# Kernel optimization log

Hardware: AMD Instinct MI355X
Metric: run time of the kernel (lower is better)

## Reference

```python
"""Hybrid YOCO-style decoder trunk: retention layers (A) followed by dilated sliding-window attention layers (B) that share one K/V.

Inputs:  x   (BATCH, SEQ, D_MODEL) residual stream
         mem (BATCH, 256, D_MODEL) fixed memory tokens
Output:  (BATCH, SEQ, D_MODEL)
Layers 0..N_A-1: RMSNorm -> one combined in-projection -> [multi-scale retention (chunkwise recurrent) | memory cross-attention],
  each branch multiplied by its own SiLU gate path, concatenated, one out-projection, residual add.
After the last A layer: RMSNorm + one projection -> K/V for the three dilation groups, shared by every B layer.
Layers N_A..DEPTH-1: RMSNorm -> one combined in-projection -> [dilated attention, three (window, dilation) head groups merged
  by their softmax denominators | memory cross-attention], SiLU gates, concatenation, one out-projection, residual add.
Final RMSNorm.
"""
import math
import jax, jax.numpy as jnp
from jax import lax

D_MODEL = 2048
BATCH = 4
SEQ = 4096
DEPTH = 4

N_A = DEPTH // 2
N_B = DEPTH - N_A
MEM_LEN = 256
RET_HEADS = 8
RET_DK = D_MODEL // 16
RET_DV = 2 * RET_DK
RET_CHUNK = 128
RET_THETA_BASE = 10000.0
DIL_CONFIG = ((128, 1), (512, 4), (2048, 16))
DIL_HEADS = 16
DIL_DH = D_MODEL // 16
DIL_BLOCK = 128
MEM_HEADS = 4
MEM_DH = D_MODEL // 8
EPS = 1e-6

RET_QK_W = RET_HEADS * RET_DK
RET_V_W = RET_HEADS * RET_DV
DIL_W = DIL_HEADS * DIL_DH
MEM_W = MEM_HEADS * MEM_DH
MIX_W_A = RET_V_W + MEM_W
MIX_W_B = DIL_W + MEM_W
IN_W_A = 2 * RET_QK_W + 2 * RET_V_W + 2 * MEM_W
IN_W_B = len(DIL_CONFIG) * DIL_W + DIL_W + 2 * MEM_W
KV_W = 2 * len(DIL_CONFIG) * DIL_W


def split_cols(a, widths):
    idx, acc = [], 0
    for w in widths[:-1]:
        acc += w
        idx.append(acc)
    return jnp.split(a, idx, axis=-1)


def rmsnorm(x, g):
    xf = x.astype(jnp.float32)
    y = xf * lax.rsqrt(jnp.mean(xf * xf, axis=-1, keepdims=True) + EPS) * g.astype(jnp.float32)
    return y.astype(x.dtype)


def rotary(t):
    S, half = t.shape[1], t.shape[-1] // 2
    inv = 1.0 / (RET_THETA_BASE ** jnp.linspace(0.0, 1.0, half, dtype=jnp.float32))
    ang = jnp.arange(S, dtype=jnp.float32)[:, None] * inv[None, :]
    cos = jnp.cos(ang)[None, :, None, :]
    sin = jnp.sin(ang)[None, :, None, :]
    tf = t.astype(jnp.float32)
    t1, t2 = tf[..., :half], tf[..., half:]
    return jnp.concatenate([t1 * cos - t2 * sin, t1 * sin + t2 * cos], axis=-1)


def retention(q, k, v):
    B, S, H, Dk = q.shape
    Dv = v.shape[-1]
    C = math.gcd(S, RET_CHUNK)
    N = S // C
    log_g = jnp.log1p(-(2.0 ** (-5.0 - jnp.arange(H, dtype=jnp.float32))))
    qc = q.reshape(B, N, C, H, Dk)
    kc = k.reshape(B, N, C, H, Dk)
    vc = v.astype(jnp.float32).reshape(B, N, C, H, Dv)
    pos = jnp.arange(C, dtype=jnp.float32)
    rel = pos[:, None] - pos[None, :]
    decay_in = jnp.where(rel >= 0, jnp.exp(jnp.maximum(rel, 0.0)[None] * log_g[:, None, None]), 0.0)
    xi = jnp.exp((pos[None, :] + 1.0) * log_g[:, None])
    zeta = jnp.exp((C - 1.0 - pos[None, :]) * log_g[:, None])
    g_chunk = jnp.exp(C * log_g)
    s = jnp.einsum('bnqhd,bnkhd->bnhqk', qc, kc) * decay_in[None, None]
    o_in = jnp.einsum('bnhqk,bnkhe->bnqhe', s, vc)
    U = jnp.einsum('bnkhd,hk,bnkhe->bnhde', kc, zeta, vc)

    def step(R, U_n):
        return g_chunk[None, :, None, None] * R + U_n, R

    _, R_prev = lax.scan(step, jnp.zeros_like(U[:, 0]), jnp.moveaxis(U, 1, 0))
    cross = jnp.einsum('bnqhd,nbhde->bnqhe', qc, R_prev) * xi.T[None, None, :, :, None]
    return (o_in + cross).reshape(B, S, H, Dv)


def memory_branch(mq, gate, mem_n, w_mem_kv):
    B, S, _ = mq.shape
    M = mem_n.shape[1]
    mk, mv = split_cols(mem_n @ w_mem_kv, [MEM_W, MEM_W])
    q = mq.reshape(B, S, MEM_HEADS, MEM_DH)
    k = mk.reshape(B, M, MEM_HEADS, MEM_DH)
    v = mv.reshape(B, M, MEM_HEADS, MEM_DH)
    s = jnp.einsum('bshd,bmhd->bhsm', q, k).astype(jnp.float32) * (MEM_DH ** -0.5)
    p = jax.nn.softmax(s, axis=-1)
    o = jnp.einsum('bhsm,bmhd->bshd', p.astype(v.dtype), v).reshape(B, S, MEM_W)
    return o * jax.nn.silu(gate)


def dilated_group(q, k, v, dil, span):
    B, S, H, D = q.shape
    n = S // dil
    Qb = math.gcd(n, DIL_BLOCK)
    nb = n // Qb

    def to_res(t):
        return t.reshape(B, n, dil, H, D).transpose(0, 2, 1, 3, 4)

    qr = to_res(q).reshape(B, dil, nb, Qb, H, D)
    pad = ((0, 0), (0, 0), (span, 0), (0, 0), (0, 0))
    kr = jnp.pad(to_res(k), pad)
    vr = jnp.pad(to_res(v), pad)
    idx = jnp.arange(nb)[:, None] * Qb + jnp.arange(Qb + span)[None, :]
    kb = kr[:, :, idx]
    vb = vr[:, :, idx]
    dist = jnp.arange(Qb)[:, None] + span - jnp.arange(Qb + span)[None, :]
    band = (dist >= 0) & (dist <= span)
    mask = band[None] & ((idx - span)[:, None, :] >= 0)
    s = jnp.einsum('bgnqhd,bgnkhd->bgnhqk', qr, kb).astype(jnp.float32) * (D ** -0.5)
    s = jnp.where(mask[None, None, :, None], s, -1e30)
    m = jnp.max(s, axis=-1, keepdims=True)
    p = jnp.exp(s - m)
    l = jnp.sum(p, axis=-1)
    o = jnp.einsum('bgnhqk,bgnkhd->bgnqhd', p, vb.astype(jnp.float32))
    o = o / jnp.transpose(l, (0, 1, 2, 4, 3))[..., None]
    lse = jnp.transpose(m[..., 0] + jnp.log(l), (0, 1, 2, 4, 3))
    o = o.reshape(B, dil, n, H, D).transpose(0, 2, 1, 3, 4).reshape(B, S, H, D)
    lse = lse.reshape(B, dil, n, H).transpose(0, 2, 1, 3).reshape(B, S, H)
    return o, lse


def retention_layer(x, g, w_in, w_mem_kv, w_out, mem_n):
    B, S, _ = x.shape
    h = rmsnorm(x, g)
    q, k, v, gate_r, mq, gate_m = split_cols(h @ w_in, [RET_QK_W, RET_QK_W, RET_V_W, RET_V_W, MEM_W, MEM_W])
    q = rotary(q.reshape(B, S, RET_HEADS, RET_DK))
    k = rotary(k.reshape(B, S, RET_HEADS, RET_DK)) * (RET_DK ** -0.5)
    o = retention(q, k, v.reshape(B, S, RET_HEADS, RET_DV))
    o = o * lax.rsqrt(jnp.mean(o * o, axis=-1, keepdims=True) + EPS)
    o_ret = o.reshape(B, S, RET_V_W).astype(x.dtype) * jax.nn.silu(gate_r)
    o_mem = memory_branch(mq, gate_m, mem_n, w_mem_kv)
    return x + jnp.concatenate([o_ret, o_mem], axis=-1) @ w_out


def shared_kv(x, g, w_kv):
    B, S, _ = x.shape
    parts = split_cols(rmsnorm(x, g) @ w_kv, [DIL_W] * (2 * len(DIL_CONFIG)))
    return [t.reshape(B, S, DIL_HEADS, DIL_DH) for t in parts]


def dilated_layer(x, g, w_in, w_mem_kv, w_out, mem_n, kv):
    B, S, _ = x.shape
    h = rmsnorm(x, g)
    n_g = len(DIL_CONFIG)
    parts = split_cols(h @ w_in, [DIL_W] * n_g + [DIL_W, MEM_W, MEM_W])
    gate_d, mq, gate_m = parts[n_g], parts[n_g + 1], parts[n_g + 2]
    outs, lses = [], []
    for gi, (window, dil) in enumerate(DIL_CONFIG):
        q = parts[gi].reshape(B, S, DIL_HEADS, DIL_DH)
        o, lse = dilated_group(q, kv[2 * gi], kv[2 * gi + 1], dil, window // dil)
        outs.append(o)
        lses.append(lse)
    alpha = jax.nn.softmax(jnp.stack(lses, axis=0), axis=0)
    o = jnp.sum(alpha[..., None] * jnp.stack(outs, axis=0), axis=0)
    o_dil = o.reshape(B, S, DIL_W).astype(x.dtype) * jax.nn.silu(gate_d)
    o_mem = memory_branch(mq, gate_m, mem_n, w_mem_kv)
    return x + jnp.concatenate([o_dil, o_mem], axis=-1) @ w_out


def setup_inputs(seed: int = 0) -> dict:
    key = jax.random.key(seed)
    ks = jax.random.split(key, 14)
    f32 = jnp.float32

    def w(k, shape, fan_in):
        return jax.random.normal(k, shape, f32) * (fan_in ** -0.5)

    def gain(k, shape):
        return 1.0 + 0.02 * jax.random.normal(k, shape, f32)

    return {
        "x": jax.random.normal(ks[0], (BATCH, SEQ, D_MODEL), f32),
        "mem": jax.random.normal(ks[1], (BATCH, MEM_LEN, D_MODEL), f32),
        "norm_a": gain(ks[2], (N_A, D_MODEL)),
        "w_in_a": w(ks[3], (N_A, D_MODEL, IN_W_A), D_MODEL),
        "w_out_a": w(ks[4], (N_A, MIX_W_A, D_MODEL), MIX_W_A),
        "norm_b": gain(ks[5], (N_B, D_MODEL)),
        "w_in_b": w(ks[6], (N_B, D_MODEL, IN_W_B), D_MODEL),
        "w_out_b": w(ks[7], (N_B, MIX_W_B, D_MODEL), MIX_W_B),
        "w_mem_kv": w(ks[8], (DEPTH, D_MODEL, 2 * MEM_W), D_MODEL),
        "mem_norm_g": gain(ks[9], (D_MODEL,)),
        "kv_norm_g": gain(ks[10], (D_MODEL,)),
        "w_kv": w(ks[11], (D_MODEL, KV_W), D_MODEL),
        "final_norm_g": gain(ks[12], (D_MODEL,)),
    }


def reference(x, mem, norm_a, w_in_a, w_out_a, norm_b, w_in_b, w_out_b, w_mem_kv, mem_norm_g, kv_norm_g, w_kv, final_norm_g):
    mem_n = rmsnorm(mem, mem_norm_g)
    kv = None
    for layer in range(DEPTH):
        if layer < N_A:
            x = retention_layer(x, norm_a[layer], w_in_a[layer], w_mem_kv[layer], w_out_a[layer], mem_n)
            if layer == N_A - 1:
                kv = shared_kv(x, kv_norm_g, w_kv)
        else:
            j = layer - N_A
            x = dilated_layer(x, norm_b[j], w_in_b[j], w_mem_kv[layer], w_out_b[j], mem_n, kv)
    return rmsnorm(x, final_norm_g)
```

## Files before the change

kernel.hip:

```cpp
#include <hip/hip_runtime.h>
#include <hip/hip_cooperative_groups.h>
#include <cstdio>
#include <cstdint>
namespace cg = cooperative_groups;

#ifndef MK_SPLIT
#define MK_SPLIT 0
#endif

#ifndef PROBE_GEMM
#define PROBE_GEMM 0
#endif
#ifndef PROBE_RET
#define PROBE_RET 0
#endif
#ifndef PROBE_ATTN
#define PROBE_ATTN 0
#endif
#define LAS __attribute__((address_space(3)))
#define DI __device__ __forceinline__
typedef unsigned short bf16_t;
typedef short bf16x8 __attribute__((ext_vector_type(8)));
typedef short s16x4 __attribute__((ext_vector_type(4)));
typedef float f32x4 __attribute__((ext_vector_type(4)));
typedef float f32x16 __attribute__((ext_vector_type(16)));
typedef unsigned u32x4 __attribute__((ext_vector_type(4)));
typedef unsigned u32x2 __attribute__((ext_vector_type(2)));
typedef __bf16 nbf16x2 __attribute__((ext_vector_type(2)));

constexpr int NT = 512;
constexpr int T_TOK = 16384, DM = 2048, SEQ = 4096;
constexpr int LDS_BYTES = 144 * 1024;
constexpr float EPS = 1e-6f;
constexpr float LOG2E = 1.4426950408889634f, LN2 = 0.6931471805599453f;

constexpr size_t MiB = 1048576;
constexpr size_t WS_KV   = 0;
constexpr size_t WS_PROJA = 0;
constexpr size_t WS_MIXA = 256 * MiB;
constexpr size_t WS_WMEMT = 352 * MiB;
constexpr size_t WS_P    = 384 * MiB;
constexpr size_t WS_HA   = 384 * MiB;
constexpr size_t WS_RPREV = 448 * MiB;
constexpr size_t WS_WKVT = 448 * MiB;
constexpr size_t WS_MEMN = 512 * MiB;
constexpr size_t WS_HB   = 544 * MiB;
constexpr size_t WS_WIN  = 576 * MiB;
constexpr size_t WS_WOUT = 616 * MiB;
constexpr size_t WS_MEMKV = 628 * MiB;
constexpr size_t WS_COS  = 644 * MiB;
constexpr size_t WS_SIN  = 645 * MiB;
constexpr size_t WS_LSE  = 646 * MiB;
constexpr size_t WS_BAR  = 648 * MiB;
constexpr size_t WS_END  = 648 * MiB + 16384;

DI unsigned pk2(float a, float b) { nbf16x2 v; v[0] = (__bf16)a; v[1] = (__bf16)b; return __builtin_bit_cast(unsigned, v); }
DI float bflo(unsigned u) { return __uint_as_float(u << 16); }
DI float bfhi(unsigned u) { return __uint_as_float(u & 0xffff0000u); }
DI float silu_f(float x) { return x / (1.f + __expf(-x)); }
DI int crow(int i, int h) { return (i & 3) + 8 * (i >> 2) + 4 * h; }
DI float wave_sum(float v) {
#pragma unroll
    for (int o = 32; o >= 1; o >>= 1) v += __shfl_xor(v, o);
    return v;
}
#define MFMA32(a, b, c) __builtin_amdgcn_mfma_f32_32x32x16_bf16((a), (b), (c), 0, 0, 0)
template <int S> DI bf16x8 pack8(const f32x16& x) {
    u32x4 p; p[0] = pk2(x[8 * S], x[8 * S + 1]); p[1] = pk2(x[8 * S + 2], x[8 * S + 3]); p[2] = pk2(x[8 * S + 4], x[8 * S + 5]); p[3] = pk2(x[8 * S + 6], x[8 * S + 7]);
    return __builtin_bit_cast(bf16x8, p);
}
DI bf16x8 tr_pair(LAS unsigned char* lo_p, LAS unsigned char* hi_p) {
    s16x4 lo = __builtin_amdgcn_ds_read_tr16_b64_v4i16((LAS s16x4*)lo_p);
    s16x4 hi = __builtin_amdgcn_ds_read_tr16_b64_v4i16((LAS s16x4*)hi_p);
    return __builtin_shufflevector(lo, hi, 0, 1, 2, 3, 4, 5, 6, 7);
}
DI f32x16 zero16() { f32x16 z; for (int i = 0; i < 16; ++i) z[i] = 0.f; return z; }

namespace pg8 {
constexpr int BM = 256, BK = 64, HALF = 128, HTB = HALF * BK * 2, STAGE_BYTES = 8 * HTB, NXCD = 8, WGM = 8;
DI int lds_byte(int r, int c) { const int st = (r >> 4) * 2 + (c >> 5), rr = r & 15, cc = c & 31, ob = rr * 64 + cc * 2; return st * 1024 + (ob ^ (((ob >> 9) & 1) << 5)); }
DI void stage_rc(int b, int& R, int& C) { const int st = b / 1024, sb = b % 1024, swz = sb ^ (((sb >> 9) & 1) << 5); R = (st >> 1) * 16 + swz / 64; C = (st & 1) * 32 + (swz % 64) / 2; }
DI int perm32(int rho) { const int n = rho >> 4, i = rho & 15; return 8 * (i >> 2) + 4 * n + (i & 3); }
struct Unit { int pm, pn; };
struct Gemm { const bf16_t* A; const bf16_t* Bt; int M, N, K, lda, dil; };
struct StaticOrder {
    int nM, nN, nwg, G, c;
    DI void init(int M, int N, int G_, int c_) { nM = M / BM; nN = N / BM; nwg = nM * nN; G = G_; c = c_; }
    DI bool next(int i, Unit& u) const {
        const long L = (long)i * G + c; if (L >= nwg) return false;
        int wgid = (int)L; { const int q = nwg / NXCD, r = nwg % NXCD, xcd = wgid % NXCD, off = wgid / NXCD; wgid = (xcd < r ? xcd * (q + 1) : r * (q + 1) + (xcd - r) * q) + off; }
        const int nig = WGM * nN, gid = wgid / nig, fm = gid * WGM, gsz = (nM - fm) < WGM ? (nM - fm) : WGM;
        u.pm = fm + ((wgid % nig) % gsz); u.pn = (wgid % nig) / gsz; return true;
    }
};
DI size_t arow0(int pm, int dil) {
    const int m0 = pm * BM; if (dil == 1) return (size_t)m0;
    const int b = m0 >> 12, rem = m0 & 4095, n = 4096 / dil, r = rem / n, i0 = rem % n;
    return (size_t)(b * 4096 + i0 * dil + r);
}
struct EpiBf16 {
    static constexpr bool PERM = true;
    bf16_t* O; int ldc; int hm; const float* ss; int dil;
    DI void operator()(const f32x4 (&acc)[2][2][4][2], const Unit& u, int wr, int wc, int fr, int fq) const {
        const int row0 = u.pm * BM + wr * 64 + fr, col0 = u.pn * BM + wc * 32 + 8 * fq;
#pragma unroll
        for (int ai = 0; ai < 2; ++ai)
#pragma unroll
            for (int m = 0; m < 4; ++m) { const int row = row0 + ai * HALF + m * 16;
#pragma unroll
                for (int bj = 0; bj < 2; ++bj) { const f32x4 v0 = acc[ai][bj][m][0], v1 = acc[ai][bj][m][1];
                    u32x4 w; w.x = pk2(v0[0], v0[1]); w.y = pk2(v0[2], v0[3]); w.z = pk2(v1[0], v1[1]); w.w = pk2(v1[2], v1[3]);
                    const int col = col0 + bj * HALF;
                    bf16_t* dst = hm ? O + ((size_t)(col >> 7) * T_TOK + row) * 128 + (col & 127) : O + (size_t)row * ldc + col;
                    *(u32x4*)dst = w; } }
    }
};
struct EpiRes {
    static constexpr bool PERM = true;
    const float* xin; float* xout;
    DI void operator()(const f32x4 (&acc)[2][2][4][2], const Unit& u, int wr, int wc, int fr, int fq) const {
        const int row0 = u.pm * BM + wr * 64 + fr, col0 = u.pn * BM + wc * 32 + 8 * fq;
#pragma unroll
        for (int ai = 0; ai < 2; ++ai)
#pragma unroll
            for (int m = 0; m < 4; ++m) { const size_t off = (size_t)(row0 + ai * HALF + m * 16) * DM + col0;
                f32x4 b[2][2];
#pragma unroll
                for (int bj = 0; bj < 2; ++bj)
#pragma unroll
                    for (int n = 0; n < 2; ++n) b[bj][n] = *(const f32x4*)(xin + off + bj * HALF + n * 4);
#pragma unroll
                for (int bj = 0; bj < 2; ++bj)
#pragma unroll
                    for (int n = 0; n < 2; ++n) *(f32x4*)(xout + off + bj * HALF + n * 4) = b[bj][n] + acc[ai][bj][m][n]; }
    }
};

template <class Epi>
DI void gemm_phase(LAS unsigned char* lds, const Gemm g, const StaticOrder& S, const Epi& E) {
    int tid = threadIdx.x;
    asm volatile("" : "+v"(tid)); __builtin_assume(tid >= 0 && tid < NT);
    const int wid = __builtin_amdgcn_readfirstlane(tid >> 6), lane = tid & 63, wr = wid >> 2, wc = wid & 3, fr = lane & 15, fq = lane >> 4;
    const int K = g.K, nt = K / BK;
    unsigned voffA[2], voffB[2];
#pragma unroll
    for (int i = 0; i < 2; ++i) { int R, C; stage_rc(tid * 16 + i * 8192, R, C); const int Rb = Epi::PERM ? ((R & ~31) + perm32(R & 31)) : R;
        voffA[i] = (unsigned)(R * g.dil * g.lda + C) * 2u; voffB[i] = (unsigned)(Rb * K + C) * 2u; }
    const size_t kstep = (size_t)(BK * 2);
    const size_t hstepA = (size_t)HALF * g.dil * g.lda * 2, hstepB = (size_t)HALF * K * 2, tstepB = 2 * hstepB;
    const unsigned ldsw = (unsigned)wid * 1024u;
    const int aoff = lds_byte(wr * 64 + fr, fq * 8), boff = lds_byte(wc * 32 + fr, fq * 8);
#define PG8_SA(b, h) (((b) * 2 + (h)) * HTB)
#define PG8_SB(b, h) ((4 + (b) * 2 + (h)) * HTB)
#define PG8_STAGE(bufoff, gbase, voff) do { _Pragma("unroll") for (int _i = 0; _i < 2; ++_i) \
        __builtin_amdgcn_global_load_lds((const unsigned*)((const char*)(gbase) + (voff)[_i]), (LAS unsigned*)(lds + (bufoff) + ldsw + _i * 8192), 16, 0, 0); } while (0)
#define PG8_LDA(dst, b, h) do { _Pragma("unroll") for (int m = 0; m < 4; ++m) _Pragma("unroll") for (int k = 0; k < 2; ++k) dst[m][k] = *(const LAS bf16x8*)(lds + PG8_SA(b, h) + aoff + m * 2048 + k * 1024); } while (0)
#define PG8_LDB(dst, b, h) do { _Pragma("unroll") for (int n = 0; n < 2; ++n) _Pragma("unroll") for (int k = 0; k < 2; ++k) dst[n][k] = *(const LAS bf16x8*)(lds + PG8_SB(b, h) + boff + n * 2048 + k * 1024); } while (0)
#define PG8_MMA(ai, bj, At, Bt) do { __builtin_amdgcn_s_setprio(1); _Pragma("unroll") for (int m = 0; m < 4; ++m) _Pragma("unroll") for (int n = 0; n < 2; ++n) _Pragma("unroll") for (int k = 0; k < 2; ++k) \
        acc[ai][bj][m][n] = __builtin_amdgcn_mfma_f32_16x16x32_bf16(Bt[n][k], At[m][k], acc[ai][bj][m][n], 0, 0, 0); __builtin_amdgcn_s_setprio(0); } while (0)
#define PG8_WAIT_V(n) asm volatile("s_waitcnt vmcnt(" #n ")" ::: "memory")
#define PG8_WAIT_L(n) asm volatile("s_waitcnt lgkmcnt(" #n ")" ::: "memory")
#define PG8_BAR __builtin_amdgcn_s_barrier()
#define PG8_SCHED __builtin_amdgcn_sched_barrier(0)
    Unit cur, nxt; int ui = 0;
    if (!S.next(0, cur)) return;
    f32x4 acc[2][2][4][2];
#pragma unroll
    for (int a = 0; a < 2; ++a)
#pragma unroll
        for (int b = 0; b < 2; ++b)
#pragma unroll
            for (int m = 0; m < 4; ++m)
#pragma unroll
                for (int n = 0; n < 2; ++n) acc[a][b][m][n] = (f32x4){0.f, 0.f, 0.f, 0.f};
    bf16x8 At[4][2], B0[2][2], B1[2][2];
    const char* cA = (const char*)g.A + arow0(cur.pm, g.dil) * (size_t)g.lda * 2; const char* cB = (const char*)g.Bt + (size_t)cur.pn * tstepB;
    PG8_STAGE(PG8_SB(0, 0), cB, voffB); PG8_STAGE(PG8_SB(0, 1), cB + hstepB, voffB); PG8_STAGE(PG8_SA(0, 0), cA, voffA); PG8_STAGE(PG8_SA(0, 1), cA + hstepA, voffA);
    if (wr == 1) PG8_BAR;
    PG8_WAIT_V(2); PG8_BAR;
    PG8_STAGE(PG8_SB(1, 0), cB + kstep, voffB); PG8_STAGE(PG8_SA(1, 0), cA + kstep, voffA); PG8_STAGE(PG8_SB(1, 1), cB + hstepB + kstep, voffB);
    PG8_WAIT_V(6); PG8_BAR;
    for (;;) {
        const bool has_next = S.next(ui + 1, nxt);
        const char* nA = has_next ? (const char*)g.A + arow0(nxt.pm, g.dil) * (size_t)g.lda * 2 : cA; const char* nB = has_next ? (const char*)g.Bt + (size_t)nxt.pn * tstepB : cB;
        for (int t = 0; t < nt; t += 2) {
            const bool last = (t == nt - 2);
            const char* a1 = cA + (size_t)(t + 1) * kstep;
            const char* a2 = last ? nA : cA + (size_t)(t + 2) * kstep; const char* b2 = last ? nB : cB + (size_t)(t + 2) * kstep;
            const char* a3 = a2 + kstep; const char* b3 = b2 + kstep;
            PG8_LDB(B0, 0, 0); PG8_LDB(B1, 0, 1); PG8_SCHED; PG8_LDA(At, 0, 0); PG8_STAGE(PG8_SA(1, 1), a1 + hstepA, voffA);
            PG8_WAIT_V(8); PG8_WAIT_L(0); PG8_BAR; PG8_MMA(0, 0, At, B0); PG8_MMA(0, 1, At, B1); PG8_BAR; PG8_SCHED;
            PG8_LDA(At, 0, 1); PG8_STAGE(PG8_SB(0, 0), b2, voffB); PG8_STAGE(PG8_SB(0, 1), b2 + hstepB, voffB); PG8_STAGE(PG8_SA(0, 0), a2, voffA);
            PG8_WAIT_V(8); PG8_WAIT_L(0); PG8_BAR; PG8_MMA(1, 0, At, B0); PG8_MMA(1, 1, At, B1); PG8_BAR; PG8_SCHED;
            PG8_LDB(B0, 1, 0); PG8_LDB(B1, 1, 1); PG8_SCHED; PG8_LDA(At, 1, 0); PG8_STAGE(PG8_SA(0, 1), a2 + hstepA, voffA);
            PG8_WAIT_V(8); PG8_WAIT_L(0); PG8_BAR; PG8_MMA(0, 0, At, B0); PG8_MMA(0, 1, At, B1); PG8_BAR; PG8_SCHED;
            PG8_LDA(At, 1, 1); PG8_STAGE(PG8_SB(1, 0), b3, voffB); PG8_STAGE(PG8_SB(1, 1), b3 + hstepB, voffB); PG8_STAGE(PG8_SA(1, 0), a3, voffA);
            PG8_WAIT_V(8); PG8_WAIT_L(0); PG8_BAR; PG8_MMA(1, 0, At, B0); PG8_MMA(1, 1, At, B1); PG8_BAR; PG8_SCHED;
        }
        if (wr == 0) PG8_BAR;
        E(acc, cur, wr, wc, fr, fq);
        if (!has_next) break;
#pragma unroll
        for (int a = 0; a < 2; ++a)
#pragma unroll
            for (int b = 0; b < 2; ++b)
#pragma unroll
                for (int m = 0; m < 4; ++m)
#pragma unroll
                    for (int n = 0; n < 2; ++n) acc[a][b][m][n] = (f32x4){0.f, 0.f, 0.f, 0.f};
        cur = nxt; cA = nA; cB = nB; ++ui;
        if (wr == 1) PG8_BAR;
    }
    PG8_WAIT_V(0);
    PG8_BAR;
#undef PG8_SA
#undef PG8_SB
#undef PG8_STAGE
#undef PG8_LDA
#undef PG8_LDB
#undef PG8_MMA
#undef PG8_WAIT_V
#undef PG8_WAIT_L
#undef PG8_BAR
#undef PG8_SCHED
}
}

template <int NCH, int CPR>
DI void load_rows(LAS unsigned char* dst, int dstride, const bf16_t* src, size_t ld, int zrows, int tid) {
    u32x4 v[NCH];
#pragma unroll
    for (int j = 0; j < NCH; ++j) { const int c = tid + NT * j, row = c / CPR, ch = c % CPR;
        v[j] = (u32x4){0u, 0u, 0u, 0u};
        if (row >= zrows) v[j] = *(const u32x4*)(src + (ptrdiff_t)row * (ptrdiff_t)ld + ch * 8); }
#pragma unroll
    for (int j = 0; j < NCH; ++j) { const int c = tid + NT * j, row = c / CPR, ch = c % CPR;
        *(LAS u32x4*)(dst + row * dstride + ch * 16) = v[j]; }
}
template <int NCH, int CPR>
DI void ld_issue(u32x4 (&v)[NCH], const bf16_t* src, size_t ld, int zrows, int tid) {
#pragma unroll
    for (int j = 0; j < NCH; ++j) { const int c = tid + NT * j, row = c / CPR, ch = c % CPR;
        v[j] = (u32x4){0u, 0u, 0u, 0u};
        if (row >= zrows) v[j] = *(const u32x4*)(src + (ptrdiff_t)row * (ptrdiff_t)ld + ch * 8); }
}
template <int NCH, int CPR>
DI void ld_commit(LAS unsigned char* dst, int dstride, const u32x4 (&v)[NCH], int tid) {
#pragma unroll
    for (int j = 0; j < NCH; ++j) { const int c = tid + NT * j, row = c / CPR, ch = c % CPR;
        *(LAS u32x4*)(dst + row * dstride + ch * 16) = v[j]; }
}
template <bool ZETA>
DI void load_rot(LAS unsigned char* dst, int dstride, const bf16_t* src, size_t ld, const float* cosT, const float* sinT, int pos0, float scale, float log2g, int tid) {
#pragma unroll
    for (int j = 0; j < 2; ++j) {
        const int c = tid + NT * j, row = c >> 3, ch = c & 7;
        const bf16_t* p = src + (size_t)row * ld + ch * 8;
        const u32x4 a = *(const u32x4*)p, b = *(const u32x4*)(p + 64);
        const float* cp = cosT + (size_t)(pos0 + row) * 64 + ch * 8; const float* sp = sinT + (size_t)(pos0 + row) * 64 + ch * 8;
        const f32x4 c0 = *(const f32x4*)cp, c1 = *(const f32x4*)(cp + 4), s0 = *(const f32x4*)sp, s1 = *(const f32x4*)(sp + 4);
        float f = scale; if (ZETA) f *= exp2f((float)(127 - row) * log2g);
        u32x4 o1, o2;
#pragma unroll
        for (int k = 0; k < 4; ++k) {
            const float x1a = bflo(a[k]), x1b = bfhi(a[k]), x2a = bflo(b[k]), x2b = bfhi(b[k]);
            const float ca = (k < 2) ? c0[2 * k] : c1[2 * k - 4], cb = (k < 2) ? c0[2 * k + 1] : c1[2 * k - 3];
            const float sa = (k < 2) ? s0[2 * k] : s1[2 * k - 4], sb = (k < 2) ? s0[2 * k + 1] : s1[2 * k - 3];
            o1[k] = pk2((x1a * ca - x2a * sa) * f, (x1b * cb - x2b * sb) * f);
            o2[k] = pk2((x1a * sa + x2a * ca) * f, (x1b * sb + x2b * cb) * f);
        }
        *(LAS u32x4*)(dst + row * dstride + ch * 16) = o1;
        *(LAS u32x4*)(dst + row * dstride + 128 + ch * 16) = o2;
    }
}

DI void transpose_seg(const float* W, int K, int N, int nsrc0, int ncols, bf16_t* WT, int drow0, LAS float* scr, int gw, int ngw, int lane) {
    const int nblk = ncols / 64, nitems = (K / 64) * nblk;
    const int kk4 = lane >> 4, c4 = (lane & 15) * 4, c = lane & 7, n8 = lane >> 3;
    for (int item = gw; item < nitems; item += ngw) {
        const int kb = item / nblk, nb = item % nblk, k0 = 64 * kb, n0 = 64 * nb;
        const float* src = W + (size_t)(k0 + kk4) * N + nsrc0 + n0 + c4;
        f32x4 v[16];
#pragma unroll
        for (int i = 0; i < 16; ++i) v[i] = *(const f32x4*)(src + (size_t)(4 * i) * N);
#pragma unroll
        for (int i = 0; i < 16; ++i) { LAS float* d = scr + (4 * i + kk4) * 65 + c4; d[0] = v[i].x; d[1] = v[i].y; d[2] = v[i].z; d[3] = v[i].w; }
        asm volatile("s_waitcnt lgkmcnt(0)" ::: "memory");
#pragma unroll
        for (int j = 0; j < 8; ++j) { const int n = n8 + 8 * j; const LAS float* s = scr + (8 * c) * 65 + n;
            u32x4 o; o.x = pk2(s[0 * 65], s[1 * 65]); o.y = pk2(s[2 * 65], s[3 * 65]); o.z = pk2(s[4 * 65], s[5 * 65]); o.w = pk2(s[6 * 65], s[7 * 65]);
            *(u32x4*)(WT + (size_t)(drow0 + n0 + n) * K + k0 + 8 * c) = o; }
        asm volatile("s_waitcnt lgkmcnt(0)" ::: "memory");
    }
}
DI void norm_row_bf16(const float* xr, const float* g, bf16_t* o, int lane) {
    f32x4 v[8]; float s = 0.f;
#pragma unroll
    for (int j = 0; j < 8; ++j) { v[j] = ((const f32x4*)xr)[lane + 64 * j]; s += (v[j].x * v[j].x + v[j].y * v[j].y) + (v[j].z * v[j].z + v[j].w * v[j].w); }
    const float rstd = rsqrtf(wave_sum(s) * (1.f / DM) + EPS);
#pragma unroll
    for (int j = 0; j < 8; ++j) { const f32x4 gg = ((const f32x4*)g)[lane + 64 * j];
        u32x2 w; w.x = pk2(v[j].x * rstd * gg.x, v[j].y * rstd * gg.y); w.y = pk2(v[j].z * rstd * gg.z, v[j].w * rstd * gg.w);
        ((u32x2*)o)[lane + 64 * j] = w; }
}
DI void norm_rows(const float* x, const float* g, bf16_t* o, int nrows, int gw, int ngw, int lane) {
    for (int m = gw; m < nrows; m += ngw) norm_row_bf16(x + (size_t)m * DM, g, o + (size_t)m * DM, lane);
}

DI void ret_state_item(LAS unsigned char* lds, const bf16_t* projA, bf16_t* rprev, const float* cosT, const float* sinT, int item, int tid) {
    asm volatile("" : "+v"(tid)); __builtin_assume(tid >= 0 && tid < NT);
    const int lane = tid & 63, w = __builtin_amdgcn_readfirstlane(tid >> 6), h = lane >> 5, blk = (lane >> 4) & 1, q4 = (lane & 15) >> 2, p4 = lane & 3;
    const int es = item & 3, hh = (item >> 2) & 7, b = item >> 5;
    const int et = w & 1, dt = w >> 1;
    const float log2g = log2f(1.f - exp2f(-5.f - (float)hh));
    const float gchunk = exp2f(128.f * log2g);
    LAS unsigned char* Kz = lds;
    LAS unsigned char* Vz = lds + 128 * 320;
    f32x16 acc = zero16();
    for (int n = 0; n < 32; ++n) {
        bf16_t* rp = rprev + ((size_t)((b * 8 + hh) * 32 + n) * 256 + 64 * es + 32 * et) * 128 + 32 * dt + (lane & 31);
#pragma unroll
        for (int i = 0; i < 16; ++i) rp[(size_t)crow(i, h) * 128] = (bf16_t)(pk2(acc[i], 0.f) & 0xffffu);
        if (n == 31) break;
        const size_t row0 = (size_t)b * SEQ + n * 128;
        load_rot<true>(Kz, 320, projA + row0 * 8192 + 1024 + hh * 128, 8192, cosT, sinT, n * 128, 0.08838834764831845f, log2g, tid);
        load_rows<2, 8>(Vz, 192, projA + row0 * 8192 + 2048 + hh * 256 + 64 * es, 8192, 0, tid);
        __syncthreads();
#pragma unroll
        for (int i = 0; i < 16; ++i) acc[i] *= gchunk;
#pragma unroll
        for (int ks = 0; ks < 8; ++ks) {
            const int r0 = 16 * ks + 8 * h + q4;
            const bf16x8 a = tr_pair(Vz + r0 * 192 + (32 * et + 16 * blk + 4 * p4) * 2, Vz + (r0 + 4) * 192 + (32 * et + 16 * blk + 4 * p4) * 2);
            const bf16x8 bb = tr_pair(Kz + r0 * 320 + (32 * dt + 16 * blk + 4 * p4) * 2, Kz + (r0 + 4) * 320 + (32 * dt + 16 * blk + 4 * p4) * 2);
            acc = MFMA32(a, bb, acc);
        }
        __syncthreads();
    }
}

DI void ret_out_item(LAS unsigned char* lds, const bf16_t* projA, const bf16_t* rprev, bf16_t* mix, const float* cosT, const float* sinT, int item, int tid) {
    asm volatile("" : "+v"(tid)); __builtin_assume(tid >= 0 && tid < NT);
    const int lane = tid & 63, w = __builtin_amdgcn_readfirstlane(tid >> 6), h = lane >> 5, blk = (lane >> 4) & 1, q4 = (lane & 15) >> 2, p4 = lane & 3, ql = lane & 31;
    const int n = item & 31, hh = (item >> 5) & 7, b = item >> 8;
    const int qsub = w & 3, eh = w >> 2;
    const float log2g = log2f(1.f - exp2f(-5.f - (float)hh));
    LAS unsigned char* Qs = lds;
    LAS unsigned char* Ks = lds + 34816;
    LAS unsigned char* Rs = lds + 69632;
    LAS unsigned char* Vs = lds;
    LAS float* red = (LAS float*)(lds + 139264);
    const size_t row0 = (size_t)b * SEQ + n * 128;
    __syncthreads();
    load_rot<false>(Qs, 272, projA + row0 * 8192 + hh * 128, 8192, cosT, sinT, n * 128, 1.f, 0.f, tid);
    load_rot<false>(Ks, 272, projA + row0 * 8192 + 1024 + hh * 128, 8192, cosT, sinT, n * 128, 0.08838834764831845f, 0.f, tid);
    load_rows<8, 16>(Rs, 272, rprev + (size_t)((b * 8 + hh) * 32 + n) * 256 * 128, 128, 0, tid);
    __syncthreads();
    bf16x8 qf[8];
#pragma unroll
    for (int ks = 0; ks < 8; ++ks) qf[ks] = *(const LAS bf16x8*)(Qs + (32 * qsub + ql) * 272 + (16 * ks + 8 * h) * 2);
    bf16x8 pf[4][2];
#pragma unroll
    for (int kt = 0; kt < 4; ++kt) {
        if (kt <= qsub) {
            f32x16 s = zero16();
#pragma unroll
            for (int ks = 0; ks < 8; ++ks) { const bf16x8 a = *(const LAS bf16x8*)(Ks + (32 * kt + ql) * 272 + (16 * ks + 8 * h) * 2); s = MFMA32(a, qf[ks], s); }
#pragma unroll
            for (int i = 0; i < 16; ++i) { const int dq = (32 * qsub + ql) - (32 * kt + crow(i, h)); s[i] = (dq >= 0) ? s[i] * __builtin_amdgcn_exp2f((float)dq * log2g) : 0.f; }
            pf[kt][0] = pack8<0>(s); pf[kt][1] = pack8<1>(s);
            __builtin_amdgcn_sched_barrier(0);
        } else { pf[kt][0] = (bf16x8){0, 0, 0, 0, 0, 0, 0, 0}; pf[kt][1] = pf[kt][0]; }
    }
    f32x16 o[4];
    const float xi = exp2f((float)(32 * qsub + ql + 1) * log2g);
#pragma unroll
    for (int et = 0; et < 4; ++et) {
        o[et] = zero16();
#pragma unroll
        for (int ks = 0; ks < 8; ++ks) { const bf16x8 a = *(const LAS bf16x8*)(Rs + (128 * eh + 32 * et + ql) * 272 + (16 * ks + 8 * h) * 2); o[et] = MFMA32(a, qf[ks], o[et]); }
#pragma unroll
        for (int i = 0; i < 16; ++i) o[et][i] *= xi;
    }
    __syncthreads();
    load_rows<8, 32>(Vs, 576, projA + row0 * 8192 + 2048 + hh * 256, 8192, 0, tid);
    __syncthreads();
#pragma unroll
    for (int et = 0; et < 4; ++et)
#pragma unroll
        for (int kt = 0; kt < 4; ++kt)
            if (kt <= qsub) {
#pragma unroll
                for (int s = 0; s < 2; ++s) {
                    const int r0 = 32 * kt + 16 * s + 4 * h + q4; const int cb = (128 * eh + 32 * et + 16 * blk + 4 * p4) * 2;
                    const bf16x8 a = tr_pair(Vs + r0 * 576 + cb, Vs + (r0 + 8) * 576 + cb);
                    o[et] = MFMA32(a, pf[kt][s], o[et]);
                }
            }
    float ss = 0.f;
#pragma unroll
    for (int et = 0; et < 4; ++et)
#pragma unroll
        for (int i = 0; i < 16; ++i) ss += o[et][i] * o[et][i];
    ss += __shfl_xor(ss, 32);
    if (h == 0) red[eh * 128 + 32 * qsub + ql] = ss;
    __syncthreads();
    const float tot = red[32 * qsub + ql] + red[128 + 32 * qsub + ql];
    const float rstd = rsqrtf(tot * (1.f / 256.f) + EPS);
    const size_t tok = row0 + 32 * qsub + ql;
    const bf16_t* gp = projA + tok * 8192 + 4096 + hh * 256 + 128 * eh + 4 * h;
    bf16_t* op = mix + tok * 3072 + hh * 256 + 128 * eh + 4 * h;
#pragma unroll
    for (int et = 0; et < 4; ++et)
#pragma unroll
        for (int i4 = 0; i4 < 4; ++i4) {
            const u32x2 gv = *(const u32x2*)(gp + 32 * et + 8 * i4);
            u32x2 wv;
            wv.x = pk2(o[et][4 * i4] * rstd * silu_f(bflo(gv.x)), o[et][4 * i4 + 1] * rstd * silu_f(bfhi(gv.x)));
            wv.y = pk2(o[et][4 * i4 + 2] * rstd * silu_f(bflo(gv.y)), o[et][4 * i4 + 3] * rstd * silu_f(bfhi(gv.y)));
            *(u32x2*)(op + 32 * et + 8 * i4) = wv;
        }
}

DI void mem_attn_item(LAS unsigned char* lds, const bf16_t* qp, size_t ldq, const bf16_t* gatep, size_t ldg, bf16_t* outp, size_t ldo,
                      const bf16_t* kmem, const bf16_t* vmem, int tid, bool dry = false) {
    asm volatile("" : "+v"(tid)); __builtin_assume(tid >= 0 && tid < NT);
    const int lane = tid & 63, w = __builtin_amdgcn_readfirstlane(tid >> 6), h = lane >> 5, blk = (lane >> 4) & 1, q4 = (lane & 15) >> 2, p4 = lane & 3, ql = lane & 31;
    LAS unsigned char* Ks = lds;
    LAS unsigned char* Vs = lds;
    __syncthreads();
    load_rows<16, 32>(Ks, 528, kmem, 8192, 0, tid);
    __syncthreads();
    const bf16_t* qrow = qp + (size_t)(32 * w + ql) * ldq + 8 * h;
    f32x16 s[8];
#pragma unroll
    for (int kt = 0; kt < 8; ++kt) s[kt] = zero16();
#pragma unroll
    for (int dh = 0; dh < 2; ++dh) {
        bf16x8 qf[8];
#pragma unroll
        for (int ks = 0; ks < 8; ++ks) qf[ks] = *(const bf16x8*)(qrow + 128 * dh + 16 * ks);
#pragma unroll
        for (int kt = 0; kt < 8; ++kt)
#pragma unroll
            for (int ks = 0; ks < 8; ++ks) { const bf16x8 a = *(const LAS bf16x8*)(Ks + (32 * kt + ql) * 528 + (128 * dh + 16 * ks + 8 * h) * 2); s[kt] = MFMA32(a, qf[ks], s[kt]); }
    }
    const float c = 0.0625f * LOG2E;
    float m = -3.0e38f;
#pragma unroll
    for (int kt = 0; kt < 8; ++kt)
#pragma unroll
        for (int i = 0; i < 16; ++i) { s[kt][i] *= c; m = fmaxf(m, s[kt][i]); }
    m = fmaxf(m, __shfl_xor(m, 32));
    float l = 0.f;
    bf16x8 pf[8][2];
#pragma unroll
    for (int kt = 0; kt < 8; ++kt) {
#pragma unroll
        for (int i = 0; i < 16; ++i) { s[kt][i] = __builtin_amdgcn_exp2f(s[kt][i] - m); l += s[kt][i]; }
        pf[kt][0] = pack8<0>(s[kt]); pf[kt][1] = pack8<1>(s[kt]);
        __builtin_amdgcn_sched_barrier(0);
    }
    l += __shfl_xor(l, 32);
    const float rl = 1.f / l;
#pragma unroll
    for (int eh = 0; eh < 2; ++eh) {
        __syncthreads();
        load_rows<8, 16>(Vs, 320, vmem + 128 * eh, 8192, 0, tid);
        __syncthreads();
        f32x16 o[4];
#pragma unroll
        for (int et = 0; et < 4; ++et) {
            o[et] = zero16();
#pragma unroll
            for (int kt = 0; kt < 8; ++kt)
#pragma unroll
                for (int sx = 0; sx < 2; ++sx) {
                    const int r0 = 32 * kt + 16 * sx + 4 * h + q4; const int cb = (32 * et + 16 * blk + 4 * p4) * 2;
                    const bf16x8 a = tr_pair(Vs + r0 * 320 + cb, Vs + (r0 + 8) * 320 + cb);
                    o[et] = MFMA32(a, pf[kt][sx], o[et]);
                }
        }
        const bf16_t* gp = gatep + (size_t)(32 * w + ql) * ldg + 128 * eh + 4 * h;
        bf16_t* op = outp + (size_t)(32 * w + ql) * ldo + 128 * eh + 4 * h;
#pragma unroll
        for (int et = 0; et < 4; ++et)
#pragma unroll
            for (int i4 = 0; i4 < 4; ++i4) {
                const u32x2 gv = *(const u32x2*)(gp + 32 * et + 8 * i4);
                u32x2 wv;
                wv.x = pk2(o[et][4 * i4] * rl * silu_f(bflo(gv.x)), o[et][4 * i4 + 1] * rl * silu_f(bfhi(gv.x)));
                wv.y = pk2(o[et][4 * i4 + 2] * rl * silu_f(bflo(gv.y)), o[et][4 * i4 + 3] * rl * silu_f(bfhi(gv.y)));
                if (!dry) *(u32x2*)(op + 32 * et + 8 * i4) = wv;
            }
    }
}

DI void dil_attn_item(LAS unsigned char* lds, bf16_t* qp, size_t ldq, const bf16_t* kp, const bf16_t* vp, float* lsep  , int i0, int tid, bool dry = false) {
    asm volatile("" : "+v"(tid)); __builtin_assume(tid >= 0 && tid < NT);
    const int lane = tid & 63, w = __builtin_amdgcn_readfirstlane(tid >> 6), h = lane >> 5, blk = (lane >> 4) & 1, q4 = (lane & 15) >> 2, p4 = lane & 3, ql = lane & 31;
    LAS unsigned char* Ks = lds;
    LAS unsigned char* Vs = lds;
    const int zr = (i0 == 0) ? 128 : 0;
    __syncthreads();
    load_rows<12, 16>(Ks, 272, kp - (ptrdiff_t)128 * 128, 128, zr, tid);
    bf16x8 qf[8];
    bf16_t* qrow = qp + (size_t)(32 * w + ql) * ldq;
#pragma unroll
    for (int ks = 0; ks < 8; ++ks) qf[ks] = *(const bf16x8*)(qrow + 16 * ks + 8 * h);
    __syncthreads();
    u32x4 vreg[12];
    ld_issue<12, 16>(vreg, vp - (ptrdiff_t)128 * 128, 128, zr, tid);
    __builtin_amdgcn_sched_barrier(0);
    f32x16 s[5];
#pragma unroll
    for (int kt = 0; kt < 5; ++kt) {
        s[kt] = zero16();
#pragma unroll
        for (int ks = 0; ks < 8; ++ks) { const bf16x8 a = *(const LAS bf16x8*)(Ks + (32 * w + 32 * kt + ql) * 272 + (16 * ks + 8 * h) * 2); s[kt] = MFMA32(a, qf[ks], s[kt]); }
    }
    const float c = 0.08838834764831845f * LOG2E;
    float m = -3.0e38f;
#pragma unroll
    for (int kt = 0; kt < 5; ++kt)
#pragma unroll
        for (int i = 0; i < 16; ++i) {
            const int kr = crow(i, h);
            bool valid = true;
            if (kt == 0) valid = (kr >= ql);
            if (kt == 4) valid = (kr <= ql);
            if (zr) valid = valid && (32 * w + 32 * kt + kr >= 128);
            s[kt][i] = valid ? s[kt][i] * c : -3.0e38f;
            m = fmaxf(m, s[kt][i]);
        }
    m = fmaxf(m, __shfl_xor(m, 32));
    float l = 0.f;
    bf16x8 pf[5][2];
#pragma unroll
    for (int kt = 0; kt < 5; ++kt) {
#pragma unroll
        for (int i = 0; i < 16; ++i) { s[kt][i] = __builtin_amdgcn_exp2f(s[kt][i] - m); l += s[kt][i]; }
        pf[kt][0] = pack8<0>(s[kt]); pf[kt][1] = pack8<1>(s[kt]);
        __builtin_amdgcn_sched_barrier(0);
    }
    l += __shfl_xor(l, 32);
    const float rl = 1.f / l;
    __syncthreads();
    ld_commit<12, 16>(Vs, 320, vreg, tid);
    __syncthreads();
    f32x16 o[4];
#pragma unroll
    for (int dt = 0; dt < 4; ++dt) {
        o[dt] = zero16();
#pragma unroll
        for (int kt = 0; kt < 5; ++kt)
#pragma unroll
            for (int sx = 0; sx < 2; ++sx) {
                const int r0 = 32 * w + 32 * kt + 16 * sx + 4 * h + q4; const int cb = (32 * dt + 16 * blk + 4 * p4) * 2;
                const bf16x8 a = tr_pair(Vs + r0 * 320 + cb, Vs + (r0 + 8) * 320 + cb);
                o[dt] = MFMA32(a, pf[kt][sx], o[dt]);
            }
    }
#pragma unroll
    for (int dt = 0; dt < 4; ++dt)
#pragma unroll
        for (int i4 = 0; i4 < 4; ++i4) {
            u32x2 wv; wv.x = pk2(o[dt][4 * i4] * rl, o[dt][4 * i4 + 1] * rl); wv.y = pk2(o[dt][4 * i4 + 2] * rl, o[dt][4 * i4 + 3] * rl);
            if (!dry) *(u32x2*)(qrow + 32 * dt + 8 * i4 + 4 * h) = wv;
        }
    if (h == 0 && !dry) lsep[(size_t)(32 * w + ql) * 16] = m * LN2 + __logf(l);
}

#define XB_TMO      128
#define XB_XCNT(j)  (256  + 64 * (j))
#define XB_XSUB(j)  (1280 + 64 * (j))
#define XB_XGEN(j)  (2304 + 64 * (j))
#define XB_TOP      3328
#define XB_TOPGEN   3392
#define XCD_BAR_WORDS 3456
#define XB_SPIN_CAP (1u << 18)

__device__ __forceinline__ unsigned xb_ld(unsigned* p)              { return __hip_atomic_load(p, __ATOMIC_RELAXED, __HIP_MEMORY_SCOPE_AGENT); }
__device__ __forceinline__ unsigned xb_add(unsigned* p, unsigned v) { return __hip_atomic_fetch_add(p, v, __ATOMIC_RELAXED, __HIP_MEMORY_SCOPE_AGENT); }
__device__ __forceinline__ unsigned xb_xcc_id() { return (unsigned)__builtin_amdgcn_s_getreg((3 << 11) | 20) & 0xFu; }
#define XB_SPIN(cond, bar) do { unsigned _sp = 0; while (cond) { __builtin_amdgcn_s_sleep(1); \
    if ((++_sp & 255u) == 0u) { if (xb_ld(&(bar)[XB_TMO])) break; if (_sp > XB_SPIN_CAP) { atomicAdd(&(bar)[XB_TMO], 1u); break; } } } } while (0)

struct XcdBarrier {
    unsigned* bar; unsigned x;
    volatile LAS unsigned* st;
};

__device__ __forceinline__ XcdBarrier xcd_barrier_post(unsigned* bar, volatile LAS unsigned* st) {
    XcdBarrier b; b.bar = bar; b.x = xb_xcc_id(); b.st = st;
    if (threadIdx.x == 0) (void)xb_add(&bar[XB_XCNT(b.x)], 1u);
    return b;
}
__device__ __forceinline__ void xcd_barrier_complete(unsigned* bar, unsigned x, unsigned& nloc, unsigned& nx) {
    const unsigned G = gridDim.x * gridDim.y * gridDim.z;
    unsigned sum, cnt, mine, sp = 0u;
    for (;;) {
        sum = 0u; cnt = 0u; mine = 0u;
#pragma unroll
        for (unsigned j = 0; j < 16; ++j) { const unsigned c = xb_ld(&bar[XB_XCNT(j)]); sum += c; cnt += (c > 0u) ? 1u : 0u; mine = (j == x) ? c : mine; }
        if (sum == G) break;
        __builtin_amdgcn_s_sleep(1);
        if ((++sp & 255u) == 0u) { if (xb_ld(&bar[XB_TMO])) break; if (sp > XB_SPIN_CAP) { atomicAdd(&bar[XB_TMO], 1u); break; } }
    }
    nloc = mine > 0u ? mine : 1u; nx = cnt > 0u ? cnt : 1u;
}

__device__ __forceinline__ void xcd_barrier(const XcdBarrier& b) {
    asm volatile("s_waitcnt vmcnt(0)" ::: "memory");
    __syncthreads();
    if (threadIdx.x == 0) {
        unsigned* bar = b.bar;
        __builtin_amdgcn_s_waitcnt(0);
        unsigned nloc = b.st[0], nx = b.st[1];
        if (nloc == 0u) { xcd_barrier_complete(bar, b.x, nloc, nx); b.st[0] = nloc; b.st[1] = nx; }
        const unsigned old = xb_add(&bar[XB_XSUB(b.x)], 1u);
        const unsigned gen = old / nloc;
        if (old + 1u == (gen + 1u) * nloc) {
            __builtin_amdgcn_fence(__ATOMIC_RELEASE, "agent");
            asm volatile("s_waitcnt vmcnt(0)" ::: "memory");
            const unsigned og = xb_add(&bar[XB_TOP], 1u);
            const unsigned tg = og / nx;
            if (og + 1u == (tg + 1u) * nx) xb_add(&bar[XB_TOPGEN], 1u);
            else XB_SPIN(xb_ld(&bar[XB_TOPGEN]) == tg, bar);
            __builtin_amdgcn_fence(__ATOMIC_ACQUIRE, "agent");
            xb_add(&bar[XB_XGEN(b.x)], 1u);
            asm volatile("s_waitcnt vmcnt(0)" ::: "memory");
        } else {
            XB_SPIN(xb_ld(&bar[XB_XGEN(b.x)]) == gen, bar);
            __builtin_amdgcn_fence(__ATOMIC_ACQUIRE, "agent");
            asm volatile("s_waitcnt vmcnt(0)" ::: "memory");
        }
    }
    __syncthreads();
}


// ... 239 lines not shown
```

Before: 5.497 ms.

## Double-buffer retention state loop with register prefetch of next chunk

The retention state recurrence now prefetches the next chunk's K, V and rotary tables into registers while the current chunk's MFMAs run. It alternates between two LDS buffers so the trailing barrier in each iteration can be dropped. This is meant to hide global-load latency in the serial 32-chunk loop and cut one sync per chunk. In exchange it raises register pressure (the prefetch struct holds many vectors) and doubles the LDS footprint used by this stage.

```diff
diff --git a/kernel.hip b/kernel.hip
--- a/kernel.hip
+++ b/kernel.hip
@@ -307,6 +307,39 @@
     for (int m = gw; m < nrows; m += ngw) norm_row_bf16(x + (size_t)m * DM, g, o + (size_t)m * DM, lane);
 }
 
+struct StRaw { u32x4 ka[2], kb[2], vv[2]; f32x4 c0[2], c1[2], s0[2], s1[2]; };
+DI void st_issue(StRaw& r, const bf16_t* projA, const float* cosT, const float* sinT, int b, int hh, int es, int n, int tid) {
+    const size_t row0 = (size_t)b * SEQ + n * 128;
+#pragma unroll
+    for (int j = 0; j < 2; ++j) {
+        const int c = tid + NT * j, row = c >> 3, ch = c & 7;
+        const bf16_t* p = projA + (row0 + row) * 8192 + 1024 + hh * 128 + ch * 8;
+        r.ka[j] = *(const u32x4*)p; r.kb[j] = *(const u32x4*)(p + 64);
+        const float* cp = cosT + (size_t)(n * 128 + row) * 64 + ch * 8; const float* sp = sinT + (size_t)(n * 128 + row) * 64 + ch * 8;
+        r.c0[j] = *(const f32x4*)cp; r.c1[j] = *(const f32x4*)(cp + 4); r.s0[j] = *(const f32x4*)sp; r.s1[j] = *(const f32x4*)(sp + 4);
+        r.vv[j] = *(const u32x4*)(projA + (row0 + row) * 8192 + 2048 + hh * 256 + 64 * es + ch * 8);
+    }
+}
+DI void st_commit(const StRaw& r, LAS unsigned char* Kz, LAS unsigned char* Vz, float log2g, int tid) {
+#pragma unroll
+    for (int j = 0; j < 2; ++j) {
+        const int c = tid + NT * j, row = c >> 3, ch = c & 7;
+        const float f = 0.08838834764831845f * exp2f((float)(127 - row) * log2g);
+        const u32x4 a = r.ka[j], b = r.kb[j]; const f32x4 c0 = r.c0[j], c1 = r.c1[j], s0 = r.s0[j], s1 = r.s1[j];
+        u32x4 o1, o2;
+#pragma unroll
+        for (int k = 0; k < 4; ++k) {
+            const float x1a = bflo(a[k]), x1b = bfhi(a[k]), x2a = bflo(b[k]), x2b = bfhi(b[k]);
+            const float ca = (k < 2) ? c0[2 * k] : c1[2 * k - 4], cb = (k < 2) ? c0[2 * k + 1] : c1[2 * k - 3];
+            const float sa = (k < 2) ? s0[2 * k] : s1[2 * k - 4], sb = (k < 2) ? s0[2 * k + 1] : s1[2 * k - 3];
+            o1[k] = pk2((x1a * ca - x2a * sa) * f, (x1b * cb - x2b * sb) * f);
+            o2[k] = pk2((x1a * sa + x2a * ca) * f, (x1b * sb + x2b * cb) * f);
+        }
+        *(LAS u32x4*)(Kz + row * 320 + ch * 16) = o1;
+        *(LAS u32x4*)(Kz + row * 320 + 128 + ch * 16) = o2;
+        *(LAS u32x4*)(Vz + row * 192 + ch * 16) = r.vv[j];
+    }
+}
 DI void ret_state_item(LAS unsigned char* lds, const bf16_t* projA, bf16_t* rprev, const float* cosT, const float* sinT, int item, int tid) {
     asm volatile("" : "+v"(tid)); __builtin_assume(tid >= 0 && tid < NT);
     const int lane = tid & 63, w = __builtin_amdgcn_readfirstlane(tid >> 6), h = lane >> 5, blk = (lane >> 4) & 1, q4 = (lane & 15) >> 2, p4 = lane & 3;
@@ -314,17 +347,19 @@
     const int et = w & 1, dt = w >> 1;
     const float log2g = log2f(1.f - exp2f(-5.f - (float)hh));
     const float gchunk = exp2f(128.f * log2g);
-    LAS unsigned char* Kz = lds;
-    LAS unsigned char* Vz = lds + 128 * 320;
     f32x16 acc = zero16();
+    StRaw raw;
+    st_issue(raw, projA, cosT, sinT, b, hh, es, 0, tid);
+#pragma unroll 1
     for (int n = 0; n < 32; ++n) {
         bf16_t* rp = rprev + ((size_t)((b * 8 + hh) * 32 + n) * 256 + 64 * es + 32 * et) * 128 + 32 * dt + (lane & 31);
 #pragma unroll
         for (int i = 0; i < 16; ++i) rp[(size_t)crow(i, h) * 128] = (bf16_t)(pk2(acc[i], 0.f) & 0xffffu);
         if (n == 31) break;
-        const size_t row0 = (size_t)b * SEQ + n * 128;
-        load_rot<true>(Kz, 320, projA + row0 * 8192 + 1024 + hh * 128, 8192, cosT, sinT, n * 128, 0.08838834764831845f, log2g, tid);
-        load_rows<2, 8>(Vz, 192, projA + row0 * 8192 + 2048 + hh * 256 + 64 * es, 8192, 0, tid);
+        LAS unsigned char* Kz = lds + (n & 1) * 65536;
+        LAS unsigned char* Vz = Kz + 128 * 320;
+        st_commit(raw, Kz, Vz, log2g, tid);
+        if (n < 30) st_issue(raw, projA, cosT, sinT, b, hh, es, n + 1, tid);
         __syncthreads();
 #pragma unroll
         for (int i = 0; i < 16; ++i) acc[i] *= gchunk;
@@ -335,8 +370,8 @@
             const bf16x8 bb = tr_pair(Kz + r0 * 320 + (32 * dt + 16 * blk + 4 * p4) * 2, Kz + (r0 + 4) * 320 + (32 * dt + 16 * blk + 4 * p4) * 2);
             acc = MFMA32(a, bb, acc);
         }
-        __syncthreads();
-    }
+    }
+    __syncthreads();
 }
 
 DI void ret_out_item(LAS unsigned char* lds, const bf16_t* projA, const bf16_t* rprev, bf16_t* mix, const float* cosT, const float* sinT, int item, int tid) {
```

Result: no change. 5.432 ms (-1.2%).
